# Kernel tuning notes

Measured on AMD Instinct MI355X. Metric: run time of the kernel, lower is better.

## Reference

```python
import math
import jax, jax.numpy as jnp
from jax import lax
import numpy as np

D_MODEL = 1024
BATCH = 8
SEQ = 2048
DEPTH = 1
DEC_BATCH = 128
DEC_SEQ = 8

N_META = 16
CHUNK = 64
CONV_W = 4
RMS_EPS = 1e-6

GDN_HEADS = 4
GDN_DK = 128
GDN_DV = 128
GDN_WIDTH = GDN_HEADS * GDN_DV
GDN_CONV_DIM = GDN_HEADS * (2 * GDN_DK + GDN_DV)

MLSTM_HEADS = 4
MLSTM_DK = 128
MLSTM_DV = 128
MLSTM_WIDTH = MLSTM_HEADS * MLSTM_DV
MLSTM_CONV_DIM = 2 * MLSTM_HEADS * MLSTM_DK

IN_SPLITS = (GDN_HEADS * GDN_DK, GDN_HEADS * GDN_DK, GDN_HEADS * GDN_DV, GDN_HEADS, GDN_HEADS, GDN_HEADS * GDN_DV,
             MLSTM_HEADS * MLSTM_DK, MLSTM_HEADS * MLSTM_DK, MLSTM_HEADS * MLSTM_DV, MLSTM_HEADS, MLSTM_HEADS, MLSTM_HEADS * MLSTM_DV,
             D_MODEL, D_MODEL)
N_IN = 2 * (GDN_HEADS * (2 * GDN_DK + 2 * GDN_DV + 2)) + 2 * D_MODEL

PEER_HEADS = 8
N_KEYS = 128
N_EXPERTS = N_KEYS * N_KEYS
PEER_TOPK = 16
PEER_DQ = 256
KEY_HALF = PEER_DQ // 2
PEER_BLOCK = 128


def rms_norm(x, gain):
    xf = x.astype(jnp.float32)
    y = xf * lax.rsqrt(jnp.mean(xf * xf, axis=-1, keepdims=True) + RMS_EPS)
    return (y * gain.astype(jnp.float32)).astype(x.dtype)


def l2norm(x):
    return x * lax.rsqrt(jnp.sum(x * x, axis=-1, keepdims=True) + RMS_EPS)


def split_cols(t, sizes):
    offs = np.cumsum(np.array(sizes))[:-1].tolist()
    return jnp.split(t, offs, axis=-1)


def heads(t, n):
    b, l, _ = t.shape
    return t.reshape(b, l, n, -1).transpose(0, 2, 1, 3).astype(jnp.float32)


def causal_conv(ext, w):
    L = ext.shape[1] - (CONV_W - 1)
    y = ext[:, 0:L] * w[0]
    for j in range(1, CONV_W):
        y = y + ext[:, j:j + L] * w[j]
    return y


def gdn_chunked(q, k, v, g, beta, S0, chunk):
    B, H, L, _ = q.shape
    nc = L // chunk

    def blocks(t):
        return t.reshape(B, H, nc, chunk, *t.shape[3:])

    q, k, v, g, beta = blocks(q), blocks(k), blocks(v), blocks(g), blocks(beta)
    G = jnp.cumsum(g, axis=-1)
    incl = jnp.tril(jnp.ones((chunk, chunk), dtype=bool))
    strict = jnp.tril(jnp.ones((chunk, chunk), dtype=bool), k=-1)
    decay = jnp.exp(jnp.where(incl, G[..., :, None] - G[..., None, :], -jnp.inf))
    kk = jnp.einsum('bhnck,bhnsk->bhncs', k, k)
    lhs = jnp.where(strict, beta[..., :, None] * decay * kk, 0.0) + jnp.eye(chunk, dtype=jnp.float32)

    def solve(rhs):
        return lax.linalg.triangular_solve(lhs, rhs, left_side=True, lower=True, unit_diagonal=True)

    u = solve(beta[..., None] * v)
    w = solve((beta * jnp.exp(G))[..., None] * k)
    qk = jnp.einsum('bhnck,bhnsk->bhncs', q, k) * decay
    q_dec = q * jnp.exp(G)[..., None]
    k_end = k * jnp.exp(G[..., -1:] - G)[..., None]
    g_end = jnp.exp(G[..., -1])
    xs = tuple(jnp.moveaxis(t, 2, 0) for t in (u, w, qk, q_dec, k_end, g_end))

    def step(S, inp):
        u_c, w_c, qk_c, qd_c, ke_c, ge_c = inp
        delta = u_c - jnp.einsum('bhck,bhvk->bhcv', w_c, S)
        o = jnp.einsum('bhck,bhvk->bhcv', qd_c, S) + jnp.einsum('bhcs,bhsv->bhcv', qk_c, delta)
        S = ge_c[..., None, None] * S + jnp.einsum('bhsv,bhsk->bhvk', delta, ke_c)
        return S, o

    S, o = lax.scan(step, S0, xs)
    return jnp.moveaxis(o, 0, 2).reshape(B, H, L, -1), S


def mlstm_chunked(q, k, v, logi, logf, C0, n0, m0, chunk):
    B, H, L, _ = q.shape
    nc = L // chunk

    def blocks(t):
        return jnp.moveaxis(t.reshape(B, H, nc, chunk, *t.shape[3:]), 2, 0)

    q, k, v, logi, logf = blocks(q), blocks(k), blocks(v), blocks(logi), blocks(logf)
    F = jnp.cumsum(logf, axis=-1)
    incl = jnp.tril(jnp.ones((chunk, chunk), dtype=bool))
    Dmat = jnp.where(incl, F[..., :, None] - F[..., None, :] + logi[..., None, :], -jnp.inf)
    Dmax = jnp.max(Dmat, axis=-1)
    qk = jnp.einsum('nbhck,nbhsk->nbhcs', q, k)
    F_end = F[..., -1]
    E = F_end[..., None] - F + logi
    E_max = jnp.max(E, axis=-1)

    def step(carry, inp):
        Cs, ns, ms = carry
        q_c, k_c, v_c, F_c, D_c, Dmx, qk_c, Fe, E_c, Emx = inp
        m_inter = F_c + ms[..., None]
        m_t = jnp.maximum(m_inter, Dmx)
        w_intra = jnp.exp(D_c - m_t[..., None]) * qk_c
        w_inter = jnp.exp(m_inter - m_t)
        num = w_inter[..., None] * jnp.einsum('bhck,bhvk->bhcv', q_c, Cs) + jnp.einsum('bhcs,bhsv->bhcv', w_intra, v_c)
        den = w_inter * jnp.einsum('bhck,bhk->bhc', q_c, ns) + jnp.sum(w_intra, axis=-1)
        h = num / jnp.maximum(jnp.abs(den), jnp.exp(-m_t))[..., None]
        m_new = jnp.maximum(Fe + ms, Emx)
        dec = jnp.exp(Fe + ms - m_new)
        wk = jnp.exp(E_c - m_new[..., None])
        Cs = dec[..., None, None] * Cs + jnp.einsum('bhs,bhsv,bhsk->bhvk', wk, v_c, k_c)
        ns = dec[..., None] * ns + jnp.einsum('bhs,bhsk->bhk', wk, k_c)
        return (Cs, ns, m_new), h

    (C, n, m), h = lax.scan(step, (C0, n0, m0), (q, k, v, F, Dmat, Dmax, qk, F_end, E, E_max))
    return jnp.moveaxis(h, 0, 2).reshape(B, H, L, -1), C, n, m


def token_mixers(xn, S0, buf_gdn, C0, n0, m0, buf_mlstm, w_in, conv_gdn, gdn_a_log, gdn_dt_bias, gdn_out_norm,
                 conv_mlstm, mlstm_i_bias, mlstm_f_bias, mlstm_out_norm, w_branch, w_out, n_pad, chunk):
    B, L, _ = xn.shape
    dt = xn.dtype
    f32 = jnp.float32
    proj = jnp.einsum('bld,de->ble', xn, w_in)
    qa, ka, va, a, b, za, qb, kb, vb, ib, fb, ob, ga, gb = split_cols(proj, IN_SPLITS)

    def pad_front(t, value=0.0):
        return jnp.pad(t, [(0, 0), (0, 0), (n_pad, 0)] + [(0, 0)] * (t.ndim - 3), constant_values=value)

    ext_a = jnp.concatenate([buf_gdn.astype(dt), jnp.concatenate([qa, ka, va], axis=-1)], axis=1)
    new_buf_gdn = ext_a[:, L:]
    qkv_a = jax.nn.silu(causal_conv(ext_a, conv_gdn))
    qa, ka, va = jnp.split(qkv_a, [GDN_HEADS * GDN_DK, 2 * GDN_HEADS * GDN_DK], axis=-1)
    qa = l2norm(heads(qa, GDN_HEADS)) * (GDN_DK ** -0.5)
    ka = l2norm(heads(ka, GDN_HEADS))
    va = heads(va, GDN_HEADS)
    g = -jnp.exp(gdn_a_log.astype(f32)) * jax.nn.softplus(a.astype(f32) + gdn_dt_bias.astype(f32))
    beta = jax.nn.sigmoid(b.astype(f32))
    o_a, S_new = gdn_chunked(pad_front(qa), pad_front(ka), pad_front(va), pad_front(g.transpose(0, 2, 1)),
                             pad_front(beta.transpose(0, 2, 1)), S0.astype(f32), chunk)
    o_a = o_a[:, :, n_pad:].transpose(0, 2, 1, 3)
    o_a = rms_norm(o_a, gdn_out_norm) * jax.nn.silu(za.astype(f32)).reshape(B, L, GDN_HEADS, GDN_DV)
    o_a = o_a.reshape(B, L, GDN_WIDTH).astype(dt)

    ext_b = jnp.concatenate([buf_mlstm.astype(dt), jnp.concatenate([qb, kb], axis=-1)], axis=1)
    new_buf_mlstm = ext_b[:, L:]
    qk_b = jax.nn.silu(causal_conv(ext_b, conv_mlstm))
    qb, kb = jnp.split(qk_b, [MLSTM_HEADS * MLSTM_DK], axis=-1)
    qb = heads(qb, MLSTM_HEADS)
    kb = heads(kb, MLSTM_HEADS) * (MLSTM_DK ** -0.5)
    vb = heads(vb, MLSTM_HEADS)
    logi = (ib.astype(f32) + mlstm_i_bias.astype(f32)).transpose(0, 2, 1)
    logf = jax.nn.log_sigmoid(fb.astype(f32) + mlstm_f_bias.astype(f32)).transpose(0, 2, 1)
    o_b, C_new, n_new, m_new = mlstm_chunked(pad_front(qb), pad_front(kb), pad_front(vb), pad_front(logi, -jnp.inf),
                                             pad_front(logf), C0.astype(f32), n0.astype(f32), m0.astype(f32), chunk)
    o_b = o_b[:, :, n_pad:].transpose(0, 2, 1, 3)
    o_b = rms_norm(o_b, mlstm_out_norm).reshape(B, L, MLSTM_WIDTH) * jax.nn.sigmoid(ob.astype(f32))
    o_b = o_b.astype(dt)

    y_a = jnp.einsum('blc,cd->bld', o_a, w_branch[:GDN_WIDTH])
    y_b = jnp.einsum('blc,cd->bld', o_b, w_branch[GDN_WIDTH:])
    merged = jax.nn.sigmoid(ga) * y_a + jax.nn.sigmoid(gb) * y_b
    out = jnp.einsum('bld,de->ble', merged, w_out)
    states = (S_new.astype(S0.dtype), new_buf_gdn.astype(buf_gdn.dtype), C_new.astype(C0.dtype),
              n_new.astype(n0.dtype), m_new.astype(m0.dtype), new_buf_mlstm.astype(buf_mlstm.dtype))
    return out, states


def peer(xn, w_query, sub_keys, expert_u, expert_v):
    B, L, D = xn.shape
    T = B * L
    n_pad = (-T) % PEER_BLOCK
    xt = jnp.pad(xn.reshape(T, D), ((0, n_pad), (0, 0))).reshape(-1, PEER_BLOCK, D)

    def block(xb):
        qh = jnp.einsum('td,de->te', xb, w_query).reshape(PEER_BLOCK, PEER_HEADS, 2, KEY_HALF)
        s = jnp.einsum('thpd,hpnd->thpn', qh, sub_keys).astype(jnp.float32)
        sv, si = lax.top_k(s, PEER_TOPK)
        cand = (sv[:, :, 0, :, None] + sv[:, :, 1, None, :]).reshape(PEER_BLOCK, PEER_HEADS, PEER_TOPK * PEER_TOPK)
        cidx = (si[:, :, 0, :, None] * N_KEYS + si[:, :, 1, None, :]).reshape(PEER_BLOCK, PEER_HEADS, PEER_TOPK * PEER_TOPK)
        top_s, pos = lax.top_k(cand, PEER_TOPK)
        eidx = jnp.take_along_axis(cidx, pos, axis=-1)
        gate = jax.nn.softmax(top_s, axis=-1).astype(xb.dtype)
        act = jax.nn.gelu(jnp.einsum('thkd,td->thk', expert_u[eidx], xb), approximate=False)
        return jnp.einsum('thk,thkd->td', gate * act, expert_v[eidx])

    y = lax.map(block, xt).reshape(-1, D)[:T]
    return y.reshape(B, L, D)


def run_trunk(h, st_gdn_S, st_gdn_conv, st_C, st_n, st_m, st_mconv, norm_mix, w_in, conv_gdn, gdn_a_log, gdn_dt_bias,
              gdn_out_norm, conv_mlstm, mlstm_i_bias, mlstm_f_bias, mlstm_out_norm, w_branch, w_out, norm_ffn,
              peer_w_query, peer_sub_keys, peer_u, peer_v, norm_final, n_pad, chunk, n_drop):
    new = [[] for _ in range(6)]
    for l in range(DEPTH):
        xn = rms_norm(h, norm_mix[l])
# ... rest of the reference not shown
```

## Files before the change

### kernel.hip

```cpp
#include <hip/hip_runtime.h>
#include <hip/hip_cooperative_groups.h>
#include <cstdio>
#include <cstdint>
namespace cg = cooperative_groups;

#define LAS __attribute__((address_space(3)))
#define PROBE_MODE 0
typedef unsigned short bf16_t;
typedef short bf16x8 __attribute__((ext_vector_type(8)));
typedef float f32x4 __attribute__((ext_vector_type(4)));
typedef unsigned u32x4 __attribute__((ext_vector_type(4)));
typedef unsigned u32x2 __attribute__((ext_vector_type(2)));
typedef float f32x2 __attribute__((ext_vector_type(2)));

constexpr int D = 1024;
constexpr int NTOK = 17536;
constexpr int NPROMPT_TOK = 16512;
constexpr int LP = 2064;
constexpr int NY = 17408;
constexpr int NIN_T = 6272;
constexpr int RESTW = 1536;

constexpr size_t O_Y = 0;
constexpr size_t O_PS = 17825792;
// ... 126 lines not shown
__device__ __forceinline__ int sw4(int x) { return (0x1320 >> (4 * x)) & 3; }
__device__ __forceinline__ void dma4_rc(int tid, int i, int& R, int& C) { const int c = tid + i * 256; R = c >> 2; C = ((c & 3) ^ sw4((R >> 2) & 3)) * 8; }
__device__ __forceinline__ void gemm_core_dma4(const bf16_t* const (&ap)[2], const bf16_t* const (&bp)[2], int nk, LAS unsigned char* lds, f32x4 (&acc)[4][4], int tid) {
    const int wid = tid >> 6, lane = tid & 63, wr = wid >> 1, wc = wid & 1, fr = lane & 15, fq = lane >> 4;
    const int fsw = (fq ^ sw4((fr >> 2) & 3)) * 16;
    const int aoff = (wr * 64 + fr) * 64 + fsw, boff = (wc * 64 + fr) * 64 + fsw;
#define D4_ISSUE(kt) do { const int _st = ((kt) & 3) * 16384; _Pragma("unroll") for (int _i = 0; _i < 2; ++_i) { \
        __builtin_amdgcn_global_load_lds((const unsigned*)(ap[_i] + (kt) * 32), (LAS unsigned*)(lds + _st + tid * 16 + _i * 4096), 16, 0, 0); \
        __builtin_amdgcn_global_load_lds((const unsigned*)(bp[_i] + (kt) * 32), (LAS unsigned*)(lds + _st + 8192 + tid * 16 + _i * 4096), 16, 0, 0); } } while (0)
    asm volatile("s_waitcnt lgkmcnt(0)" ::: "memory");
    __builtin_amdgcn_s_barrier();
    D4_ISSUE(0); D4_ISSUE(1); D4_ISSUE(2);
    for (int t = 0; t < nk; ++t) {
        if (t + 2 < nk) asm volatile("s_waitcnt vmcnt(8)" ::: "memory");
        else if (t + 1 < nk) asm volatile("s_waitcnt vmcnt(4)" ::: "memory");
        else asm volatile("s_waitcnt vmcnt(0)" ::: "memory");
        asm volatile("s_waitcnt lgkmcnt(0)" ::: "memory");
        __builtin_amdgcn_s_barrier();
        asm volatile("" ::: "memory");
        if (t + 3 < nk) D4_ISSUE(t + 3);
        LAS unsigned char* sa = lds + (t & 3) * 16384;
        LAS unsigned char* sb = sa + 8192;
        bf16x8 af[4], bfr[4];
#pragma unroll
        for (int m = 0; m < 4; ++m) af[m] = *(const LAS bf16x8*)(sa + aoff + m * 1024);
#pragma unroll
        for (int n = 0; n < 4; ++n) bfr[n] = *(const LAS bf16x8*)(sb + boff + n * 1024);
#pragma unroll
        for (int m = 0; m < 4; ++m)
#pragma unroll
            for (int n = 0; n < 4; ++n) acc[m][n] = __builtin_amdgcn_mfma_f32_16x16x32_bf16(bfr[n], af[m], acc[m][n], 0, 0, 0);
    }
#undef D4_ISSUE
}
#define ACC_ZERO2(acc) do { _Pragma("unroll") for (int _m = 0; _m < 4; ++_m) _Pragma("unroll") for (int _n = 0; _n < 2; ++_n) acc[_m][_n] = f32x4{0.f, 0.f, 0.f, 0.f}; } while (0)
#define ACC_ZERO(acc) do { _Pragma("unroll") for (int _m = 0; _m < 4; ++_m) _Pragma("unroll") for (int _n = 0; _n < 4; ++_n) acc[_m][_n] = f32x4{0.f, 0.f, 0.f, 0.f}; } while (0)

__device__ __forceinline__ const float* tok_xrow(const Params& p, int g) {
    if (g < 0) return (const float*)(p.ws + OFF_ZROW);
    if (g < NPROMPT_TOK) { const int b = g / LP, t = g - b * LP; return t < 16 ? p.in[8] + t * 1024 : p.in[0] + ((size_t)b * 2048 + (t - 16)) * 1024; }
    return p.in[1] + (size_t)(g - NPROMPT_TOK) * 1024;
}
__device__ __forceinline__ const float* yrow_xrow(const Params& p, int yrow) { return yrow < 16384 ? p.in[0] + (size_t)yrow * 1024 : p.in[1] + (size_t)(yrow - 16384) * 1024; }

__device__ __forceinline__ int win_srccol(int np) {
    if (np < 1536) return np;
    if (np < 2560) return 2056 + (np - 1536);
    if (np < 3072) return 3080 + (np - 2560);
    if (np < 3584) return 1544 + (np - 3072);
    if (np < 4096) return 3600 + (np - 3584);
    if (np < 5120) return 4112 + (np - 4096);
    if (np < 6144) return 5136 + (np - 5120);
    int j = np - 6144;
    if (j < 4) return 1536 + j;
    if (j < 8) return 1540 + (j - 4);
    if (j < 12) return 3592 + (j - 8);
    if (j < 16) return 3596 + (j - 12);
    return -1;
}

__device__ void phase0(const Params& p, LAS unsigned char* lds, int tid) {
    LAS float* tile = (LAS float*)lds;
    for (int u = blockIdx.x; u < 2592; u += gridDim.x) {
        const float* src; bf16_t* dst; int N, nt, kt, wsel; bool remap = false;
        if (u < 1568) { src = p.in[10]; dst = (bf16_t*)(p.ws + OFF_WIN); N = 6160; nt = u >> 4; kt = u & 15; remap = true; wsel = 0; }
        else if (u < 1824) { int v = u - 1568; src = p.in[19]; dst = (bf16_t*)(p.ws + OFF_WB); N = 1024; nt = v >> 4; kt = v & 15; wsel = 1; }
        else if (u < 2080) { int v = u - 1824; src = p.in[20]; dst = (bf16_t*)(p.ws + OFF_WO); N = 1024; nt = v >> 4; kt = v & 15; wsel = 2; }
        else { int v = u - 2080; src = p.in[22]; dst = (bf16_t*)(p.ws + OFF_WQ); N = 2048; nt = v >> 4; kt = v & 15; wsel = 3; }
        const int c = tid & 63, r0 = tid >> 6;
        int sc = nt * 64 + c; if (remap) sc = win_srccol(sc);
        for (int r = r0; r < 64; r += 4) {
            const int k = kt * 64 + r;
            float gk = 1.f;
            if (wsel == 0) gk = p.in[9][k];
            else if (wsel == 1) gk = k < 512 ? p.in[14][k & 127] : p.in[18][k - 512];
            else if (wsel == 3) gk = p.in[21][k];
            tile[r * 65 + c] = sc >= 0 ? src[(size_t)k * N + sc] * gk : 0.f;
        }
        __syncthreads();
        const int cc2 = (tid & 31) * 2, rr0 = tid >> 5;
        for (int rr = rr0; rr < 64; rr += 8) {
            unsigned v = cvtpk(tile[cc2 * 65 + rr], tile[(cc2 + 1) * 65 + rr]);
            *(unsigned*)(dst + (size_t)(nt * 64 + rr) * 1024 + kt * 64 + cc2) = v;
        }
        __syncthreads();
    }
    {
        const float* ks = p.in[23]; bf16_t* kd = (bf16_t*)(p.ws + OFF_KEYS);
        for (int i = (blockIdx.x * 256 + tid) * 4; i < 262144; i += gridDim.x * 256 * 4) {
            f32x4 v = *(const f32x4*)(ks + i);
            u32x2 o; o[0] = cvtpk(v[0], v[1]); o[1] = cvtpk(v[2], v[3]);
            *(u32x2*)(kd + i) = o;
        }
        const size_t NE = (size_t)16384 * 1024, stride = (size_t)gridDim.x * 256 * 16;
        unsigned char* pub = p.ws + OFF_PUB; unsigned char* pvb = p.ws + OFF_PVB;
        for (size_t i = ((size_t)blockIdx.x * 256 + tid) * 16; i < NE; i += stride) {
            u32x4 ou, ov;
#pragma unroll
            for (int q = 0; q < 4; ++q) {
                const f32x4 a = *(const f32x4*)(p.in[24] + i + q * 4), c = *(const f32x4*)(p.in[25] + i + q * 4);
                int w = __builtin_amdgcn_cvt_pk_fp8_f32(fminf(fmaxf(a[0] * 256.f, -448.f), 448.f), fminf(fmaxf(a[1] * 256.f, -448.f), 448.f), 0, false);
                w = __builtin_amdgcn_cvt_pk_fp8_f32(fminf(fmaxf(a[2] * 256.f, -448.f), 448.f), fminf(fmaxf(a[3] * 256.f, -448.f), 448.f), w, true);
                ou[q] = (unsigned)w;
                int z = __builtin_amdgcn_cvt_pk_fp8_f32(fminf(fmaxf(c[0] * 64.f, -448.f), 448.f), fminf(fmaxf(c[1] * 64.f, -448.f), 448.f), 0, false);
                z = __builtin_amdgcn_cvt_pk_fp8_f32(fminf(fmaxf(c[2] * 64.f, -448.f), 448.f), fminf(fmaxf(c[3] * 64.f, -448.f), 448.f), z, true);
                ov[q] = (unsigned)z;
            }
            *(u32x4*)(pub + i) = ou;
            *(u32x4*)(pvb + i) = ov;
        }
    }
    if (blockIdx.x == 0) { float* z = (float*)(p.ws + OFF_ZROW); for (int i = tid; i < 1024; i += 256) z[i] = 0.f; }
    {
        const int lane = tid & 63, gw = blockIdx.x * 4 + (tid >> 6), nw = gridDim.x * 4;
        float* RS0 = (float*)(p.ws + OFF_RSTD0);
        for (int g = gw; g < NTOK; g += nw) {
            const float* src = tok_xrow(p, g);
            bf16_t* dst = g < 16384 ? (bf16_t*)(p.out + O_SS) + (size_t)g * 1024 : (bf16_t*)(p.ws + OFF_XNB) + (size_t)(g - 16384) * 1024;
            float ss = 0.f;
#pragma unroll
            for (int j = 0; j < 4; ++j) {
                f32x4 v = *(const f32x4*)(src + j * 256 + lane * 4); ss += v[0] * v[0] + v[1] * v[1] + v[2] * v[2] + v[3] * v[3];
                u32x2 o; o[0] = cvtpk(v[0], v[1]); o[1] = cvtpk(v[2], v[3]);
                *(u32x2*)(dst + j * 256 + lane * 4) = o;
            }
            ss = wave_sum(ss);
            if (lane == 0) RS0[g] = rsqrtf(ss * (1.f / 1024.f) + 1e-6f);
        }
    }
}

__device__ void phase1(const Params& p, LAS unsigned char* lds, int tid) {
    const float* RS0 = (const float*)(p.ws + OFF_RSTD0);
    const bf16_t* WIN = (const bf16_t*)(p.ws + OFF_WIN);
    bf16_t* QKVG = (bf16_t*)(p.ws + OFF_QKVG);
    bf16_t* QKM = (bf16_t*)(p.ws + OFF_QKM);
    bf16_t* REST = (bf16_t*)(p.ws + OFF_REST);
    float* GATES = (float*)(p.ws + OFF_GATES);
    const int wid = tid >> 6, lane = tid & 63, wr = wid >> 1, wc = wid & 1, fr = lane & 15, fq = lane >> 4;
    int R[4], C[4];
#pragma unroll
    for (int i = 0; i < 4; ++i) stage_rc(tid * 16 + i * 4096, R[i], C[i]);
    LAS float* ctl = (LAS float*)lds;
    LAS float* ssq = (LAS float*)(lds + 66048);
    const bool xmap = (gridDim.x & 7) == 0;
    const int xg = blockIdx.x & 7, xs = blockIdx.x >> 3, xn = gridDim.x >> 3;
    for (int it = xmap ? xs : blockIdx.x; it < (xmap ? 594 : 144 * 33); it += (xmap ? xn : gridDim.x)) {
        int mt, cj;
        if (xmap) { if (it < 576) { mt = it >> 2; cj = xg + 8 * (it & 3); } else { mt = xg + 8 * (it - 576); cj = 32; } }
        else { mt = it / 33; cj = it - mt * 33; }
        const int ct = cj < 32 ? cj : 48;
        const bool sample = mt >= 136;
        const int b = mt / 17, ti = mt - b * 17;
        auto tok_of_row = [&](int r) -> int {
            if (sample) return NPROMPT_TOK + (mt - 136) * 128 + r;
            int t = 125 * ti - 3 + r; return (t >= 0 && t < LP) ? b * LP + t : -1; };
        const bf16_t* ap[2]; const bf16_t* bp[2];
#pragma unroll
        for (int i = 0; i < 2; ++i) {
            int Rr, Cc; dma4_rc(tid, i, Rr, Cc);
            const int g = tok_of_row(Rr);
            const bf16_t* xr = g < 0 ? (const bf16_t*)(p.ws + OFF_ZROW) : (g < 16384 ? (const bf16_t*)(p.out + O_SS) + (size_t)g * 1024 : (const bf16_t*)(p.ws + OFF_XNB) + (size_t)(g - 16384) * 1024);
            ap[i] = xr + Cc; bp[i] = WIN + (size_t)(ct * 128 + Rr) * 1024 + Cc;
        }
        f32x4 acc[4][4];
        ACC_ZERO(acc);
        gemm_core_dma4(ap, bp, 32, lds, acc, tid);
#pragma unroll
        for (int m = 0; m < 4; ++m) {
            const int g = tok_of_row(wr * 64 + m * 16 + fr);
            const float rs = g >= 0 ? RS0[g] : 0.f;
#pragma unroll
            for (int n = 0; n < 4; ++n) acc[m][n] *= rs;
        }
        if (ct < 20) {
            __syncthreads();
#pragma unroll
            for (int m = 0; m < 4; ++m)
#pragma unroll
                for (int n = 0; n < 4; ++n)
#pragma unroll
                    for (int j = 0; j < 4; ++j) ctl[(wr * 64 + m * 16 + fr) * 129 + wc * 64 + n * 16 + fq * 4 + j] = acc[m][n][j];
            __syncthreads();
            const bool gdn = ct < 12; const int cc0 = gdn ? ct * 128 : (ct - 12) * 128; const int CD = gdn ? 1536 : 1024;
            if (!sample && ti == 16) {
                float* dst = p.out + (gdn ? O_PCONV : O_PMCONV) + (size_t)b * 3 * CD;
                for (int idx = tid; idx < 384; idx += 256) { int rr = idx >> 7, c = idx & 127; dst[rr * CD + cc0 + c] = ctl[(64 + rr) * 129 + c]; }
            }
            if (sample) {
                float* dst = p.out + (gdn ? O_SCONV : O_SMCONV);
                for (int idx = tid; idx < 16 * 384; idx += 256) {
                    int s = idx / 384, rem = idx - s * 384, rr = rem >> 7, c = rem & 127, bs = (mt - 136) * 16 + s;
                    dst[((size_t)bs * 3 + rr) * CD + cc0 + c] = ctl[(s * 8 + 5 + rr) * 129 + c];
                }
            }
            {
                const int c = tid & 127, half = tid >> 7;
                const float* cw = gdn ? p.in[11] : p.in[15];
                const float w0 = cw[0 * CD + cc0 + c], w1 = cw[1 * CD + cc0 + c], w2 = cw[2 * CD + cc0 + c], w3 = cw[3 * CD + cc0 + c];
                if (!sample) {
                    const int r0 = half ? 64 : 3, r1 = half ? 128 : 64;
                    float x3 = ctl[(r0 - 3) * 129 + c], x2 = ctl[(r0 - 2) * 129 + c], x1 = ctl[(r0 - 1) * 129 + c];
                    __syncthreads();
                    for (int r = r0; r < r1; ++r) {
                        float x0 = ctl[r * 129 + c];
                        float y = w0 * x3 + w1 * x2 + w2 * x1 + w3 * x0;
                        ctl[r * 129 + c] = siluf_(y);
                        x3 = x2; x2 = x1; x1 = x0;
                    }
                } else {
                    const float* st = gdn ? p.in[3] : p.in[7];
                    __syncthreads();
                    for (int s = half * 8; s < half * 8 + 8; ++s) {
                        const int bs = (mt - 136) * 16 + s;
                        float x3 = st[((size_t)bs * 3 + 0) * CD + cc0 + c], x2 = st[((size_t)bs * 3 + 1) * CD + cc0 + c], x1 = st[((size_t)bs * 3 + 2) * CD + cc0 + c];
                        for (int q = 0; q < 8; ++q) {
                            const int r = s * 8 + q;
                            float x0 = ctl[r * 129 + c];
                            float y = w0 * x3 + w1 * x2 + w2 * x1 + w3 * x0;
                            ctl[r * 129 + c] = siluf_(y);
                            x3 = x2; x2 = x1; x1 = x0;
                        }
                    }
                }
            }
            __syncthreads();
            const int row = tid & 127, hf = tid >> 7;
            float rs = 1.f;
            if (ct < 8) {
                float s = 0.f;
                for (int i = 0; i < 64; ++i) { float v = ctl[row * 129 + hf * 64 + i]; s += v * v; }
                ssq[hf * 128 + row] = s;
                __syncthreads();
                rs = rsqrtf(ssq[row] + ssq[128 + row] + 1e-6f);
                if (ct < 4) rs *= 0.08838834764831845f;
            } else if (ct >= 16) rs = 0.08838834764831845f;
            const int g = tok_of_row(row);
            const bool valid = sample || (row >= 3 && g >= 0);
            if (valid) {
                bf16_t* dst = (gdn ? QKVG + (size_t)g * 1536 : QKM + (size_t)g * 1024) + cc0 + hf * 64;
                for (int i = 0; i < 64; i += 8) {
                    float v[8];
#pragma unroll
                    for (int q = 0; q < 8; ++q) v[q] = ctl[row * 129 + hf * 64 + i + q] * rs;
                    u32x4 o; o[0] = cvtpk(v[0], v[1]); o[1] = cvtpk(v[2], v[3]); o[2] = cvtpk(v[4], v[5]); o[3] = cvtpk(v[6], v[7]);
                    *(u32x4*)(dst + i) = o;
                }
            }
            __syncthreads();
        } else if (ct < 48) {
            const int mode = ct < 24 ? 0 : (ct < 28 ? 1 : 2);
#pragma unroll
            for (int m = 0; m < 4; ++m) {
                const int row = wr * 64 + m * 16 + fr; const int g = tok_of_row(row);
                const bool valid = sample || (row >= 3 && g >= 0);
                if (!valid) continue;
                bf16_t* dst = REST + (size_t)g * RESTW + (ct - 20) * 128 + wc * 64 + fq * 4;
#pragma unroll
                for (int n = 0; n < 4; ++n) {
                    f32x4 v = acc[m][n];
                    if (mode == 1) { for (int j = 0; j < 4; ++j) v[j] = siluf_(v[j]); }
                    else if (mode == 2) { for (int j = 0; j < 4; ++j) v[j] = sigmoidf_(v[j]); }
                    u32x2 o; o[0] = cvtpk(v[0], v[1]); o[1] = cvtpk(v[2], v[3]);
                    *(u32x2*)(dst + n * 16) = o;
                }
            }
        } else {
            if (wc == 0) {
#pragma unroll
                for (int m = 0; m < 4; ++m) {
                    const int row = wr * 64 + m * 16 + fr; const int g = tok_of_row(row);
                    const bool valid = sample || (row >= 3 && g >= 0);
                    if (!valid) continue;
                    f32x4 v = acc[m][0], o;
#pragma unroll
                    for (int j = 0; j < 4; ++j) {
                        float x = v[j], r;
                        if (fq == 0) r = __expf(-__expf(p.in[12][j]) * softplusf_(x + p.in[13][j]));
                        else if (fq == 1) r = sigmoidf_(x);
                        else if (fq == 2) r = x + p.in[16][j];
                        else { float z = x + p.in[17][j]; r = -softplusf_(-z); }
                        o[j] = r;
                    }
                    *(f32x4*)(GATES + (size_t)g * 16 + fq * 4) = o;
                }
            }
        }
    }
}

__device__ __forceinline__ float row8_sum(float x) { x += dppf<0x141>(x); x += dppf<0x4E>(x); x += dppf<0xB1>(x); return x; }

template <int MIX>
__device__ void scan_unit(const Params& p, LAS unsigned char* lds, int tid, int b, int h, int rg, bool sample) {
    const int T = sample ? 8 : LP;
    const size_t g0 = sample ? (size_t)NPROMPT_TOK + b * 8 : (size_t)b * LP;
    const int wave = tid >> 6, lane = tid & 63, rr = lane >> 3, kq = lane & 7;
    const int row32 = wave * 8 + rr, row = rg * 32 + row32;
    const bf16_t* QKVG = (const bf16_t*)(p.ws + OFF_QKVG);
    const bf16_t* QKM = (const bf16_t*)(p.ws + OFF_QKM);
    const bf16_t* REST = (const bf16_t*)(p.ws + OFF_REST);
    const float* GATES = (const float*)(p.ws + OFF_GATES);
    bf16_t* oraw = (bf16_t*)(p.ws + OFF_ORAW);
    f32x2 S[8]; f32x2 n2 = f32x2{0.f, 0.f}; float mrun = 0.f;
#pragma unroll
    for (int i = 0; i < 8; ++i) S[i] = f32x2{0.f, 0.f};
    if (sample) {
        const float* s0 = (MIX == 0 ? p.in[2] : p.in[4]) + ((size_t)(b * 4 + h) * 128 + row) * 128 + kq * 16;
#pragma unroll
        for (int c = 0; c < 4; ++c) { const f32x4 a = *(const f32x4*)(s0 + c * 4); S[c * 2] = f32x2{a[0], a[1]}; S[c * 2 + 1] = f32x2{a[2], a[3]}; }
        if (MIX == 1) {
            const float* n0 = p.in[5] + (size_t)(b * 4 + h) * 128 + kq * 16 + rr * 2;
            n2 = f32x2{n0[0], n0[1]};
            mrun = p.in[6][b * 4 + h];
        }
    }
    LAS float* kbuf = (LAS float*)lds;
    LAS float* qbuf = (LAS float*)(lds + 16384);
    LAS float* vbuf = (LAS float*)(lds + 32768);
    LAS float* g1 = (LAS float*)(lds + 36864);
    LAS float* g2 = (LAS float*)(lds + 36992);
    LAS float* obuf = (LAS float*)(lds + 37120);
    __syncthreads();
    for (int t0 = 0; t0 < T; t0 += 32) {
        const int nt = min(32, T - t0);
        {
            const int tt = tid >> 3, part = tid & 7;
            if (tt < nt) {
                const size_t g = g0 + t0 + tt;
                const bf16_t* qs; const bf16_t* ks;
                if (MIX == 0) { qs = QKVG + g * 1536 + h * 128 + part * 16; ks = qs + 512; }
                else { qs = QKM + g * 1024 + h * 128 + part * 16; ks = qs + 512; }
                u32x4 k0 = *(const u32x4*)ks, k1 = *(const u32x4*)(ks + 8), q0 = *(const u32x4*)qs, q1 = *(const u32x4*)(qs + 8);
                LAS f32x4* kd = (LAS f32x4*)(kbuf + tt * 128 + part * 16);
                LAS f32x4* qd = (LAS f32x4*)(qbuf + tt * 128 + part * 16);
                kd[0] = f32x4{bflo(k0[0]), bfhi(k0[0]), bflo(k0[1]), bfhi(k0[1])}; kd[1] = f32x4{bflo(k0[2]), bfhi(k0[2]), bflo(k0[3]), bfhi(k0[3])};
                kd[2] = f32x4{bflo(k1[0]), bfhi(k1[0]), bflo(k1[1]), bfhi(k1[1])}; kd[3] = f32x4{bflo(k1[2]), bfhi(k1[2]), bflo(k1[3]), bfhi(k1[3])};
                qd[0] = f32x4{bflo(q0[0]), bfhi(q0[0]), bflo(q0[1]), bfhi(q0[1])}; qd[1] = f32x4{bflo(q0[2]), bfhi(q0[2]), bflo(q0[3]), bfhi(q0[3])};
                qd[2] = f32x4{bflo(q1[0]), bfhi(q1[0]), bflo(q1[1]), bfhi(q1[1])}; qd[3] = f32x4{bflo(q1[2]), bfhi(q1[2]), bflo(q1[3]), bfhi(q1[3])};
            }
            if (tid < 128) {
                const int t2 = tid >> 2, hv = tid & 3;
                if (t2 < nt) {
                    const size_t g = g0 + t0 + t2;
                    const bf16_t* vs = (MIX == 0 ? QKVG + g * 1536 + 1024 : REST + g * RESTW) + h * 128 + rg * 32 + hv * 8;
                    u32x4 v0 = *(const u32x4*)vs;
                    LAS f32x4* vd = (LAS f32x4*)(vbuf + t2 * 32 + hv * 8);
                    vd[0] = f32x4{bflo(v0[0]), bfhi(v0[0]), bflo(v0[1]), bfhi(v0[1])}; vd[1] = f32x4{bflo(v0[2]), bfhi(v0[2]), bflo(v0[3]), bfhi(v0[3])};
                }
            } else if (tid < 160) {
                const int t2 = tid - 128;
                if (t2 < nt) { const size_t g = g0 + t0 + t2; g1[t2] = GATES[g * 16 + (MIX ? 8 : 0) + h]; g2[t2] = GATES[g * 16 + (MIX ? 12 : 4) + h]; }
            }
        }
        __syncthreads();
#pragma unroll 2
        for (int tt = 0; tt < nt; ++tt) {
            f32x2 k2[8], q2[8];
#pragma unroll
            for (int c = 0; c < 4; ++c) {
                const f32x4 ka = *(const LAS f32x4*)(kbuf + tt * 128 + kq * 16 + c * 4), qa = *(const LAS f32x4*)(qbuf + tt * 128 + kq * 16 + c * 4);
                k2[c * 2] = f32x2{ka[0], ka[1]}; k2[c * 2 + 1] = f32x2{ka[2], ka[3]};
                q2[c * 2] = f32x2{qa[0], qa[1]}; q2[c * 2 + 1] = f32x2{qa[2], qa[3]};
            }
            const float vt = vbuf[tt * 32 + row32];
            const float ga = g1[tt], gb = g2[tt];
            float o;
            if (MIX == 0) {
                f32x2 pr = S[0] * k2[0], pr2 = S[1] * k2[1];
#pragma unroll
                for (int i = 2; i < 8; i += 2) { pr = S[i] * k2[i] + pr; pr2 = S[i + 1] * k2[i + 1] + pr2; }
                pr = pr + pr2;
                const float r = row8_sum(pr[0] + pr[1]);
                const float coef = gb * (vt - ga * r);
                const f32x2 c2 = f32x2{coef, coef}, a2 = f32x2{ga, ga};
#pragma unroll
                for (int i = 0; i < 8; ++i) S[i] = a2 * S[i] + c2 * k2[i];
                f32x2 po = S[0] * q2[0], po2 = S[1] * q2[1];
#pragma unroll
                for (int i = 2; i < 8; i += 2) { po = S[i] * q2[i] + po; po2 = S[i + 1] * q2[i + 1] + po2; }
                po = po + po2;
                o = row8_sum(po[0] + po[1]);
            } else {
                const float mn = fmaxf(gb + mrun, ga);
                const float fd = __expf(gb + mrun - mn), iw = __expf(ga - mn);
                mrun = mn;
                const float iv = iw * vt;
                const f32x2 f2 = f32x2{fd, fd}, i2 = f32x2{iv, iv}, w2 = f32x2{iw, iw};
                f32x2 pdl;
#pragma unroll
                for (int i = 0; i < 8; ++i) S[i] = f2 * S[i] + i2 * k2[i];
                {
                    const f32x2 kn = *(const LAS f32x2*)(kbuf + tt * 128 + kq * 16 + rr * 2), qn = *(const LAS f32x2*)(qbuf + tt * 128 + kq * 16 + rr * 2);
                    n2 = f2 * n2 + w2 * kn;
                    pdl = n2 * qn;
                }
                f32x2 pn = S[0] * q2[0], pn2 = S[1] * q2[1];
#pragma unroll
                for (int i = 2; i < 8; i += 2) { pn = S[i] * q2[i] + pn; pn2 = S[i + 1] * q2[i + 1] + pn2; }
                pn = pn + pn2;
                const float num = row8_sum(pn[0] + pn[1]), den = wave_sum(pdl[0] + pdl[1]);
                o = num * __builtin_amdgcn_rcpf(fmaxf(fabsf(den), __expf(-mn)));
            }
            obuf[tt * 32 + row32] = o;
        }
        __syncthreads();
        {
            const int tt = tid >> 3, part = tid & 7;
            if (tt < nt) {
                const int t = t0 + tt;
                if (sample || t >= 16) {
                    const size_t yrow = sample ? (size_t)16384 + b * 8 + t : (size_t)b * 2048 + (t - 16);
                    const f32x4 ov = *(const LAS f32x4*)(obuf + tt * 32 + part * 4);
                    u32x2 ow; ow[0] = cvtpk(ov[0], ov[1]); ow[1] = cvtpk(ov[2], ov[3]);
                    *(u32x2*)(oraw + yrow * 1024 + MIX * 512 + h * 128 + rg * 32 + part * 4) = ow;
                }
            }
        }
    }
    {
        float* sd = p.out + (sample ? (MIX == 0 ? O_SS : O_SC) : (MIX == 0 ? O_PS : O_PC)) + ((size_t)(b * 4 + h) * 128 + row) * 128 + kq * 16;
#pragma unroll
        for (int c = 0; c < 4; ++c) *(f32x4*)(sd + c * 4) = f32x4{S[c * 2][0], S[c * 2][1], S[c * 2 + 1][0], S[c * 2 + 1][1]};
        if (MIX == 1 && rg == 0 && wave == 0) {
            float* nd = p.out + (sample ? O_SN : O_PN) + (size_t)(b * 4 + h) * 128 + kq * 16 + rr * 2;
            nd[0] = n2[0]; nd[1] = n2[1];
            if (lane == 0) p.out[(sample ? O_SM : O_PM) + b * 4 + h] = mrun;
        }
    }
    __syncthreads();
}

__device__ void phase2(const Params& p, LAS unsigned char* lds, int tid) {
    auto run_prompt = [&](int u) {
        const int mix = u >> 7, v = u & 127, b = v >> 4, h = (v >> 2) & 3, rg = v & 3;
        if (mix == 0) scan_unit<0>(p, lds, tid, b, h, rg, false); else scan_unit<1>(p, lds, tid, b, h, rg, false);
    };
    auto run_sample = [&](int w) {
        const int mix = w >> 11, v = w & 2047, b = v >> 4, h = (v >> 2) & 3, rg = v & 3;
        if (mix == 0) scan_unit<0>(p, lds, tid, b, h, rg, true); else scan_unit<1>(p, lds, tid, b, h, rg, true);
    };
    if (gridDim.x >= 512) {
        if (blockIdx.x < 256) run_prompt(blockIdx.x);
        else for (int w = blockIdx.x - 256; w < 4096; w += gridDim.x - 256) run_sample(w);
    } else {
        for (int u = blockIdx.x; u < 256 + 4096; u += gridDim.x) { if (u < 256) run_prompt(u); else run_sample(u - 256); }
    }
}

__device__ void phase3(const Params& p, int tid) {
    const int lane = tid & 63, gw = blockIdx.x * 4 + (tid >> 6), nw = gridDim.x * 4;
    const bf16_t* ORAW = (const bf16_t*)(p.ws + OFF_ORAW);
    float* RSH = (float*)(p.ws + OFF_RSTDH);
    for (int yrow = gw; yrow < NY; yrow += nw) {
#pragma unroll
        for (int j = 0; j < 4; ++j) {
            const u32x2 w = *(const u32x2*)(ORAW + (size_t)yrow * 1024 + j * 256 + lane * 4);
            const float a0 = bflo(w[0]), a1 = bfhi(w[0]), a2 = bflo(w[1]), a3 = bfhi(w[1]);
            float ss = a0 * a0 + a1 * a1 + a2 * a2 + a3 * a3;
            ss = half32_sum(ss);
            if ((lane & 31) == 0) RSH[(size_t)yrow * 8 + (j >> 1) * 4 + (j & 1) * 2 + (lane >> 5)] = rsqrtf(ss * (1.f / 128.f) + 1e-6f);
        }
    }
}

__device__ void phase4(const Params& p, LAS unsigned char* lds, int tid) {
    const bf16_t* ORAW = (const bf16_t*)(p.ws + OFF_ORAW);
    const bf16_t* WB = (const bf16_t*)(p.ws + OFF_WB);
    const bf16_t* WIN = (const bf16_t*)(p.ws + OFF_WIN);
    const bf16_t* REST = (const bf16_t*)(p.ws + OFF_REST);
    const float* RS0 = (const float*)(p.ws + OFF_RSTD0);
    const float* RSH = (const float*)(p.ws + OFF_RSTDH);
    bf16_t* MERGED = (bf16_t*)(p.ws + OFF_MERGED);
    const int wid = tid >> 6, lane = tid & 63, wr = wid >> 1, wc = wid & 1, fr = lane & 15, fq = lane >> 4;
    int R[4], C[4];
#pragma unroll
    for (int i = 0; i < 4; ++i) stage_rc(tid * 16 + i * 4096, R[i], C[i]);
    const bool xmap = (gridDim.x & 7) == 0;
    const int xg = blockIdx.x & 7, xs = blockIdx.x >> 3, xn = gridDim.x >> 3;
    for (int it = xmap ? xs : blockIdx.x; it < (xmap ? 272 : 136 * 16); it += (xmap ? xn : gridDim.x)) {
        const int mt = xmap ? (it >> 1) : (it >> 4), ct = xmap ? (xg + 8 * (it & 1)) : (it & 15);
        ASrc ax, ao; const bf16_t* bp[4];
        f32x4 acc[4][2];
        u32x2 pg2[2][4][2];
        LAS u32x4* pal = (LAS u32x4*)(lds + 65536 + tid * 16);
        ax.b0 = (const char*)(mt < 128 ? p.in[0] : p.in[1]);
#pragma unroll
        for (int i = 0; i < 4; ++i) ax.o0[i] = (unsigned)(((mt < 128 ? mt : mt - 128) * 128 + R[i]) * 1024 + C[i]) * 4u;
        ao.b0 = (const char*)ORAW; ao.b1 = (const char*)REST; ao.b2 = (const char*)RSH;
        {
            f32x4 accg[4][4];
#pragma unroll
            for (int i = 0; i < 4; ++i) {
                const int r = R[i], wcg = r >> 6, w = r & 63, gsel = w >> 5, col = wcg * 32 + (w & 31);
                bp[i] = WIN + (size_t)(4096 + gsel * 1024 + ct * 64 + col) * 1024 + C[i];
            }
            ACC_ZERO(accg);
            gemm_core2<3, 4>(ax, bp, 16, lds, accg, tid);
#pragma unroll
            for (int m = 0; m < 4; ++m) {
                const float r0 = RS0[yrow_to_tok(mt * 128 + wr * 64 + m * 16 + fr)];
#pragma unroll
                for (int n = 0; n < 4; ++n) {
                    const f32x4 v = accg[m][n];
                    pg2[n >> 1][m][n & 1][0] = cvtpk(sigmoidf_(v[0] * r0), sigmoidf_(v[1] * r0));
                    pg2[n >> 1][m][n & 1][1] = cvtpk(sigmoidf_(v[2] * r0), sigmoidf_(v[3] * r0));
                }
            }
        }
#pragma unroll
        for (int pass = 0; pass < 2; ++pass) {
#pragma unroll
            for (int i = 0; i < 4; ++i) {
                const int yr = mt * 128 + R[i]; const int g = yrow_to_tok(yr);
                ao.o0[i] = (unsigned)(yr * 1024 + pass * 512 + C[i]) * 2u;
                ao.o1[i] = (unsigned)(g * RESTW + 512 + pass * 512 + C[i]) * 2u;
                ao.o2[i] = (unsigned)(yr * 8 + pass * 4) * 4u;
                bp[i] = WB + (size_t)(ct * 64 + (R[i] & 63)) * 1024 + pass * 512 + C[i];
            }
            ACC_ZERO2(acc);
            gemm_core2<4, 2>(ao, bp, 8, lds, acc, tid);
            if (pass == 0) {
#pragma unroll
                for (int m = 0; m < 4; ++m) {
                    u32x4 w;
#pragma unroll
                    for (int n = 0; n < 2; ++n) {
                        const f32x4 v = acc[m][n];
                        w[n * 2] = cvtpk(v[0] * bflo(pg2[pass][m][n][0]), v[1] * bfhi(pg2[pass][m][n][0]));
                        w[n * 2 + 1] = cvtpk(v[2] * bflo(pg2[pass][m][n][1]), v[3] * bfhi(pg2[pass][m][n][1]));
                    }
                    pal[m * 256] = w;
                }
            } else {
#pragma unroll
                for (int m = 0; m < 4; ++m) {
                    const int yrow = mt * 128 + wr * 64 + m * 16 + fr;
                    bf16_t* dst = MERGED + (size_t)yrow * 1024 + ct * 64 + wc * 32 + fq * 4;
                    const u32x4 w = pal[m * 256];
#pragma unroll
                    for (int n = 0; n < 2; ++n) {
                        const f32x4 v = acc[m][n];
                        u32x2 o;
                        o[0] = cvtpk(bflo(w[n * 2]) + v[0] * bflo(pg2[pass][m][n][0]), bfhi(w[n * 2]) + v[1] * bfhi(pg2[pass][m][n][0]));
                        o[1] = cvtpk(bflo(w[n * 2 + 1]) + v[2] * bflo(pg2[pass][m][n][1]), bfhi(w[n * 2 + 1]) + v[3] * bfhi(pg2[pass][m][n][1]));
                        *(u32x2*)(dst + n * 16) = o;
                    }
                }
            }
        }
    }
}

__device__ void phase5(const Params& p, LAS unsigned char* lds, int tid) {
    const bf16_t* MERGED = (const bf16_t*)(p.ws + OFF_MERGED);
    const bf16_t* WO = (const bf16_t*)(p.ws + OFF_WO);
    float* H2 = p.out + O_Y;
    const int wid = tid >> 6, lane = tid & 63, wr = wid >> 1, wc = wid & 1, fr = lane & 15, fq = lane >> 4;
    int R[4], C[4];
#pragma unroll
    for (int i = 0; i < 4; ++i) stage_rc(tid * 16 + i * 4096, R[i], C[i]);
    for (int tile = blockIdx.x; tile < 136 * 8; tile += gridDim.x) {
        const int mt = tile >> 3, ct = tile & 7;
        const bf16_t* ap[2]; const bf16_t* bp[2];
#pragma unroll
        for (int i = 0; i < 2; ++i) { int Rr, Cc; dma4_rc(tid, i, Rr, Cc); ap[i] = MERGED + (size_t)(mt * 128 + Rr) * 1024 + Cc; bp[i] = WO + (size_t)(ct * 128 + Rr) * 1024 + Cc; }
        f32x4 acc[4][4];
        ACC_ZERO(acc);
        gemm_core_dma4(ap, bp, 32, lds, acc, tid);
#pragma unroll
        for (int m = 0; m < 4; ++m) {
            const int yrow = mt * 128 + wr * 64 + m * 16 + fr;
            const float* hs = yrow_xrow(p, yrow) + ct * 128 + wc * 64 + fq * 4;
            float* dst = H2 + (size_t)yrow * 1024 + ct * 128 + wc * 64 + fq * 4;
#pragma unroll
            for (int n = 0; n < 4; ++n) {
                f32x4 hv = *(const f32x4*)(hs + n * 16);
                f32x4 v = acc[m][n];
                *(f32x4*)(dst + n * 16) = f32x4{hv[0] + v[0], hv[1] + v[1], hv[2] + v[2], hv[3] + v[3]};
            }
        }
    }
}

__device__ void phase5b(const Params& p, int tid) {
    const int lane = tid & 63, gw = blockIdx.x * 4 + (tid >> 6), nw = gridDim.x * 4;
    const float* H2 = p.out + O_Y;
    float* RS2 = (float*)(p.ws + OFF_RSTD2);
    for (int yrow = gw; yrow < NY; yrow += nw) {
        const float* src = H2 + (size_t)yrow * 1024;
        float ss = 0.f;
#pragma unroll
        for (int j = 0; j < 4; ++j) { f32x4 v = *(const f32x4*)(src + j * 256 + lane * 4); ss += v[0] * v[0] + v[1] * v[1] + v[2] * v[2] + v[3] * v[3]; }
        ss = wave_sum(ss);
        if (lane == 0) RS2[yrow] = rsqrtf(ss * (1.f / 1024.f) + 1e-6f);
    }
}

__device__ __forceinline__ void topk16_of_128(float a, float bq, int lane, float& outv, int& outi) {
    unsigned ka = __float_as_uint(a), kb = __float_as_uint(bq);
    ka ^= (ka & 0x80000000u) ? 0xffffffffu : 0x80000000u;
    kb ^= (kb & 0x80000000u) ? 0xffffffffu : 0x80000000u;
    ka = (ka & ~127u) | (unsigned)(127 - lane);
    kb = (kb & ~127u) | (unsigned)(63 - lane);
    unsigned T = 0u;
#pragma unroll 4
    for (int bit = 31; bit >= 0; --bit) {
        const unsigned cand = T | (1u << bit);
        const int cnt = __builtin_popcountll(__ballot(ka >= cand)) + __builtin_popcountll(__ballot(kb >= cand));
        if (cnt >= 16) T = cand;
    }
    unsigned long long ma = __ballot(ka >= T), mb = __ballot(kb >= T);
    unsigned mykey = 0u;
#pragma nounroll
    for (int i = 0; i < 16; ++i) {
        unsigned kj;
        if (ma != 0ull) { const int L = __builtin_ctzll(ma); ma &= ma - 1ull; kj = (unsigned)__builtin_amdgcn_readlane((int)ka, L); }
        else { const int L = __builtin_ctzll(mb); mb &= mb - 1ull; kj = (unsigned)__builtin_amdgcn_readlane((int)kb, L); }
        if (lane == i) mykey = kj;
    }
    int rk = 0;
#pragma unroll
    for (int j = 0; j < 16; ++j) { const unsigned kj = (unsigned)__builtin_amdgcn_readlane((int)mykey, j); rk += (kj > mykey) ? 1 : 0; }
    const int dstl = lane < 16 ? rk : lane;
    const unsigned sk = (unsigned)__builtin_amdgcn_ds_permute(dstl * 4, (int)mykey);
    const unsigned fb = (sk & 0x80000000u) ? (sk ^ 0x80000000u) : ~sk;
    outv = __uint_as_float(fb);
    outi = 127 - (int)(sk & 127u);
}

__device__ void phase6(const Params& p, LAS unsigned char* lds, int tid) {
    const float* H2 = p.out + O_Y;
    const bf16_t* WQ = (const bf16_t*)(p.ws + OFF_WQ);
    const bf16_t* KEYSB = (const bf16_t*)(p.ws + OFF_KEYS);
    const float* RS2 = (const float*)(p.ws + OFF_RSTD2);
    bf16_t* SVB = (bf16_t*)(p.ws + OFF_SVB);
    unsigned char* SIB = (unsigned char*)(p.ws + OFF_SIB);
    const int wid = tid >> 6, lane = tid & 63, wr = wid >> 1, wc = wid & 1, fr = lane & 15, fq = lane >> 4;
    int R[4], C[4];
#pragma unroll
    for (int i = 0; i < 4; ++i) stage_rc(tid * 16 + i * 4096, R[i], C[i]);
    const bool xmap = (gridDim.x & 7) == 0;
    const int xg = blockIdx.x & 7, xs = blockIdx.x >> 3, xn = gridDim.x >> 3;
    for (int it = xmap ? xs : blockIdx.x; it < (xmap ? 272 : 136 * 16); it += (xmap ? xn : gridDim.x)) {
        const int mt = xmap ? (it >> 1) : (it >> 4), hp = xmap ? (xg + 8 * (it & 1)) : (it & 15);
        ASrc as; const bf16_t* bp[4];
#pragma unroll
        for (int i = 0; i < 4; ++i) { as.a[i] = H2 + (size_t)(mt * 128 + R[i]) * 1024 + C[i]; bp[i] = WQ + (size_t)(hp * 128 + R[i]) * 1024 + C[i]; }
        f32x4 acc[4][4];
        ACC_ZERO(acc);
        gemm_core2<1>(as, bp, 16, lds, acc, tid);
        __syncthreads();
#pragma unroll
        for (int m = 0; m < 4; ++m) {
            const int r = wr * 64 + m * 16 + fr;
            const float rs = RS2[mt * 128 + r];
#pragma unroll
            for (int n = 0; n < 4; ++n) {
                const f32x4 v = acc[m][n];
                u32x2 o; o[0] = cvtpk(v[0] * rs, v[1] * rs); o[1] = cvtpk(v[2] * rs, v[3] * rs);
                *(LAS u32x2*)(lds + wc * 32768 + lds_byte(r, n * 16 + fq * 4)) = o;
            }
        }
#pragma unroll
        for (int t = 0; t < 2; ++t)
#pragma unroll
            for (int i = 0; i < 4; ++i)
                __builtin_amdgcn_global_load_lds((const unsigned*)(KEYSB + (size_t)(hp * 128 + R[i]) * 128 + C[i] + t * 64), (LAS unsigned*)(lds + t * 32768 + 16384 + tid * 16 + i * 4096), 16, 0, 0);
        asm volatile("s_waitcnt vmcnt(0)" ::: "memory");
        __syncthreads();
        ACC_ZERO(acc);
        {
            int aoff[2], boff[2];
#pragma unroll
            for (int k = 0; k < 2; ++k) { aoff[k] = lds_byte(wr * 64 + fr, k * 32 + fq * 8); boff[k] = lds_byte(wc * 64 + fr, k * 32 + fq * 8); }
#pragma unroll
            for (int t = 0; t < 2; ++t) {
                LAS unsigned char* sa = lds + t * 32768;
                LAS unsigned char* sb = sa + 16384;
#pragma unroll
                for (int k = 0; k < 2; ++k) {
                    bf16x8 af[4], bfr[4];
#pragma unroll
                    for (int m = 0; m < 4; ++m) af[m] = *(const LAS bf16x8*)(sa + aoff[k] + m * 2048);
#pragma unroll
                    for (int n = 0; n < 4; ++n) bfr[n] = *(const LAS bf16x8*)(sb + boff[k] + n * 2048);
#pragma unroll
                    for (int m = 0; m < 4; ++m)
#pragma unroll
                        for (int n = 0; n < 4; ++n) acc[m][n] = __builtin_amdgcn_mfma_f32_16x16x32_bf16(bfr[n], af[m], acc[m][n], 0, 0, 0);
                }
            }
        }
        __syncthreads();
        LAS float* sct = (LAS float*)lds;
#pragma unroll
        for (int m = 0; m < 4; ++m)
#pragma unroll
            for (int n = 0; n < 4; ++n)
#pragma unroll
                for (int j = 0; j < 4; ++j) sct[(wr * 64 + m * 16 + fr) * 129 + wc * 64 + n * 16 + fq * 4 + j] = acc[m][n][j];
        __syncthreads();
#pragma nounroll
        for (int rr = 0; rr < 32; ++rr) {
            const int row = wid * 32 + rr;
            float ov; int oi;
            topk16_of_128(sct[row * 129 + lane], sct[row * 129 + 64 + lane], lane, ov, oi);
            if (lane < 16) {
                const size_t o = ((size_t)(mt * 128 + row) * 16 + hp) * 16 + lane;
                SVB[o] = (bf16_t)(cvtpk(ov, 0.f) & 0xffffu);
                SIB[o] = (unsigned char)oi;
            }
        }
        __syncthreads();
    }
}

__device__ void phase8(const Params& p, int tid) {
    const int lane = tid & 63, gw = blockIdx.x * 4 + (tid >> 6), nw = gridDim.x * 4;
    float* Y = p.out + O_Y;
    const bf16_t* SVB = (const bf16_t*)(p.ws + OFF_SVB);
    const unsigned char* SIB = (const unsigned char*)(p.ws + OFF_SIB);
    const unsigned char* PUB = p.ws + OFF_PUB;
    const unsigned char* PVB = p.ws + OFF_PVB;
    int ci, cj;
    if (lane < 16) { ci = 0; cj = lane; } else if (lane < 24) { ci = 1; cj = lane - 16; } else if (lane < 29) { ci = 2; cj = lane - 24; } else if (lane < 33) { ci = 3; cj = lane - 29; }
    else if (lane < 36) { ci = 4; cj = lane - 33; } else if (lane < 38) { ci = 5; cj = lane - 36; } else if (lane < 40) { ci = 6; cj = lane - 38; } else if (lane < 42) { ci = 7; cj = lane - 40; }
    else if (lane < 50) { ci = lane - 34; cj = 0; } else { ci = 0; cj = 0; }
    const bool cvalid = lane < 50;
    const int cid = ci * 16 + cj;
    auto select = [&](unsigned sv01, unsigned si01, int& te, float& gate) {
        const float v0 = __uint_as_float(sv01 << 16), v1 = __uint_as_float(sv01 & 0xffff0000u);
        const int i0 = (int)(si01 & 0xffu), i1 = (int)(si01 >> 8);
        const float cv = __shfl(v0, ci) + __shfl(v1, cj);
        const int ecand = __shfl(i0, ci) * 128 + __shfl(i1, cj);
        unsigned key = __float_as_uint(cv);
        key ^= (key & 0x80000000u) ? 0xffffffffu : 0x80000000u;
        key = cvalid ? ((key & ~255u) | (unsigned)(255 - cid)) : 0u;
        int rk = 0;
#pragma unroll 10
        for (int j = 0; j < 50; ++j) { const unsigned kj = (unsigned)__builtin_amdgcn_readlane((int)key, j); rk += (kj > key) ? 1 : 0; }
        const int dstl = cvalid ? rk : lane;
        const unsigned sk = (unsigned)__builtin_amdgcn_ds_permute(dstl * 4, (int)key);
        te = __builtin_amdgcn_ds_permute(dstl * 4, ecand) & 16383;
        const unsigned fb = (sk & 0x80000000u) ? (sk ^ 0x80000000u) : ~sk;
        const float tv = __uint_as_float(fb);
        const float mx = __int_as_float(__builtin_amdgcn_readlane(__float_as_int(tv), 0));
// ... 167 lines not shown
```

Measured before the change: 2.801 ms.

## Replicate mLSTM normaliser per lane to drop wave-wide reduction; cap sample blocks

The mLSTM normaliser state is now held in full by each 8-lane row group, the same layout as the key vector, instead of split as two elements per lane. Its dot product with q then needs only the cheap 8-lane DPP reduction instead of a full wave reduction plus two extra LDS loads each timestep. The cost is redundant normaliser updates in every row group and more registers. Separately, sample scan work is now limited to 128 blocks, leaving any further blocks idle, which may reduce contention with the prompt scans but lowers parallelism for the sample units.

```diff
diff --git a/kernel.hip b/kernel.hip
--- a/kernel.hip
+++ b/kernel.hip
@@ -452,16 +452,17 @@
     const bf16_t* REST = (const bf16_t*)(p.ws + OFF_REST);
     const float* GATES = (const float*)(p.ws + OFF_GATES);
     bf16_t* oraw = (bf16_t*)(p.ws + OFF_ORAW);
-    f32x2 S[8]; f32x2 n2 = f32x2{0.f, 0.f}; float mrun = 0.f;
-#pragma unroll
-    for (int i = 0; i < 8; ++i) S[i] = f32x2{0.f, 0.f};
+    f32x2 S[8], nv[8]; float mrun = 0.f;
+#pragma unroll
+    for (int i = 0; i < 8; ++i) { S[i] = f32x2{0.f, 0.f}; nv[i] = f32x2{0.f, 0.f}; }
     if (sample) {
         const float* s0 = (MIX == 0 ? p.in[2] : p.in[4]) + ((size_t)(b * 4 + h) * 128 + row) * 128 + kq * 16;
 #pragma unroll
         for (int c = 0; c < 4; ++c) { const f32x4 a = *(const f32x4*)(s0 + c * 4); S[c * 2] = f32x2{a[0], a[1]}; S[c * 2 + 1] = f32x2{a[2], a[3]}; }
         if (MIX == 1) {
-            const float* n0 = p.in[5] + (size_t)(b * 4 + h) * 128 + kq * 16 + rr * 2;
-            n2 = f32x2{n0[0], n0[1]};
+            const float* n0 = p.in[5] + (size_t)(b * 4 + h) * 128 + kq * 16;
+#pragma unroll
+            for (int c = 0; c < 4; ++c) { const f32x4 a = *(const f32x4*)(n0 + c * 4); nv[c * 2] = f32x2{a[0], a[1]}; nv[c * 2 + 1] = f32x2{a[2], a[3]}; }
             mrun = p.in[6][b * 4 + h];
         }
     }
@@ -537,19 +538,12 @@
                 mrun = mn;
                 const float iv = iw * vt;
                 const f32x2 f2 = f32x2{fd, fd}, i2 = f32x2{iv, iv}, w2 = f32x2{iw, iw};
-                f32x2 pdl;
-#pragma unroll
-                for (int i = 0; i < 8; ++i) S[i] = f2 * S[i] + i2 * k2[i];
-                {
-                    const f32x2 kn = *(const LAS f32x2*)(kbuf + tt * 128 + kq * 16 + rr * 2), qn = *(const LAS f32x2*)(qbuf + tt * 128 + kq * 16 + rr * 2);
-                    n2 = f2 * n2 + w2 * kn;
-                    pdl = n2 * qn;
-                }
-                f32x2 pn = S[0] * q2[0], pn2 = S[1] * q2[1];
-#pragma unroll
-                for (int i = 2; i < 8; i += 2) { pn = S[i] * q2[i] + pn; pn2 = S[i + 1] * q2[i + 1] + pn2; }
-                pn = pn + pn2;
-                const float num = row8_sum(pn[0] + pn[1]), den = wave_sum(pdl[0] + pdl[1]);
+#pragma unroll
+                for (int i = 0; i < 8; ++i) { S[i] = f2 * S[i] + i2 * k2[i]; nv[i] = f2 * nv[i] + w2 * k2[i]; }
+                f32x2 pn = S[0] * q2[0], pd = nv[0] * q2[0];
+#pragma unroll
+                for (int i = 1; i < 8; ++i) { pn = S[i] * q2[i] + pn; pd = nv[i] * q2[i] + pd; }
+                const float num = row8_sum(pn[0] + pn[1]), den = row8_sum(pd[0] + pd[1]);
                 o = num * __builtin_amdgcn_rcpf(fmaxf(fabsf(den), __expf(-mn)));
             }
             obuf[tt * 32 + row32] = o;
@@ -572,10 +566,11 @@
         float* sd = p.out + (sample ? (MIX == 0 ? O_SS : O_SC) : (MIX == 0 ? O_PS : O_PC)) + ((size_t)(b * 4 + h) * 128 + row) * 128 + kq * 16;
 #pragma unroll
         for (int c = 0; c < 4; ++c) *(f32x4*)(sd + c * 4) = f32x4{S[c * 2][0], S[c * 2][1], S[c * 2 + 1][0], S[c * 2 + 1][1]};
-        if (MIX == 1 && rg == 0 && wave == 0) {
-            float* nd = p.out + (sample ? O_SN : O_PN) + (size_t)(b * 4 + h) * 128 + kq * 16 + rr * 2;
-            nd[0] = n2[0]; nd[1] = n2[1];
-            if (lane == 0) p.out[(sample ? O_SM : O_PM) + b * 4 + h] = mrun;
+        if (MIX == 1 && rg == 0 && wave == 0 && rr == 0) {
+            float* nd = p.out + (sample ? O_SN : O_PN) + (size_t)(b * 4 + h) * 128 + kq * 16;
+#pragma unroll
+            for (int c = 0; c < 4; ++c) *(f32x4*)(nd + c * 4) = f32x4{nv[c * 2][0], nv[c * 2][1], nv[c * 2 + 1][0], nv[c * 2 + 1][1]};
+            if (kq == 0) p.out[(sample ? O_SM : O_PM) + b * 4 + h] = mrun;
         }
     }
     __syncthreads();
@@ -592,7 +587,9 @@
     };
     if (gridDim.x >= 512) {
         if (blockIdx.x < 256) run_prompt(blockIdx.x);
-        else for (int w = blockIdx.x - 256; w < 4096; w += gridDim.x - 256) run_sample(w);
+        else if (blockIdx.x < 384) {
+            for (int w = blockIdx.x - 256; w < 4096; w += 128) run_sample(w);
+        }
     } else {
         for (int u = blockIdx.x; u < 256 + 4096; u += gridDim.x) { if (u < 256) run_prompt(u); else run_sample(u - 256); }
     }
```

Measured after the change: 2.783 ms. No clear change (-0.6%).
